# Kernel tuning notes

Measured on AMD Instinct MI355X. Metric: run time of the kernel, lower is better.

Reference implementation:

```python
"""Two-layer hybrid streaming-encoder trunk (chunk-causal).

Each layer applies three pre-RMSNorm residual sub-layers:
  1. Parallel head-group token mixing (Hymba-style). One combined input projection
     D_MODEL -> [q|k|v (stick-breaking) | GLU input (Conformer conv) | u (S5 SSM)].
     Group A: stick-breaking attention, 8 heads x 64, strictly causal, QK-norm.
     Group B: Conformer conv module on 256 channels: GLU -> causal depthwise conv (31)
              -> LayerNorm -> swish -> pointwise projection.
     Group C: S5 diagonal complex SSM, 16 channel groups x 16 channels, each group
              driving a 64-dim complex state (ZOH), associative scan, Re(Cx)+Du, GLU.
     Each branch output is RMS-normalised per group, concatenated (1024) and passed
     through one output projection.
  2. Cross-attention (4 heads x 256, QK-norm, softmax) into 256 memory tokens.
  3. Dense SwiGLU FFN (hidden 2816).
Inputs: x (BATCH, SEQ, D_MODEL), mem (BATCH, 256, D_MODEL), per-layer stacked weights.
Output: (BATCH, SEQ, D_MODEL).
"""
import math
import jax, jax.numpy as jnp
from jax import lax

D_MODEL = 1024
BATCH = 2
SEQ = 8192
DEPTH = 2

N_MEM = 256
SB_HEADS = 8
SB_HEAD_DIM = 64
SB_WIDTH = SB_HEADS * SB_HEAD_DIM
SB_BLOCK = 128
CONV_CH = 256
CONV_WIDTH = 31
SSM_CH = 256
SSM_GROUP = 16
SSM_GROUPS = SSM_CH // SSM_GROUP
SSM_STATE = 64
MIX_WIDTH = SB_WIDTH + CONV_CH + SSM_CH
IN_PROJ = 3 * SB_WIDTH + 2 * CONV_CH + SSM_CH
XA_HEADS = 4
XA_HEAD_DIM = D_MODEL // XA_HEADS
XA_WIDTH = XA_HEADS * XA_HEAD_DIM
FFN_HIDDEN = ((int(math.ceil(8 * D_MODEL / 3)) + 255) // 256) * 256
EPS = 1e-6


def rms_norm(x, g):
    xf = x.astype(jnp.float32)
    y = xf * lax.rsqrt(jnp.mean(xf * xf, axis=-1, keepdims=True) + EPS)
    return (y * g.astype(jnp.float32)).astype(x.dtype)


def layer_norm(x, g, b):
    xf = x.astype(jnp.float32)
    mu = jnp.mean(xf, axis=-1, keepdims=True)
    var = jnp.mean(jnp.square(xf - mu), axis=-1, keepdims=True)
    y = (xf - mu) * lax.rsqrt(var + EPS)
    return (y * g.astype(jnp.float32) + b.astype(jnp.float32)).astype(x.dtype)


def stick_breaking_attention(q, k, v):
    bsz, L, H, hd = q.shape
    nb = L // SB_BLOCK
    kh = k.transpose(0, 2, 1, 3)
    vh = v.transpose(0, 2, 1, 3)
    q_blocks = q.transpose(0, 2, 1, 3).reshape(bsz, H, nb, SB_BLOCK, hd).transpose(2, 0, 1, 3, 4)
    key_pos = jnp.arange(L)
    scale = hd ** -0.5

    def one_block(args):
        qb, blk = args
        z = jnp.einsum('bhqd,bhkd->bhqk', qb, kh).astype(jnp.float32) * scale
        q_pos = blk * SB_BLOCK + jnp.arange(SB_BLOCK)
        mask = key_pos[None, :] < q_pos[:, None]
        log_1mb = jnp.where(mask, jax.nn.log_sigmoid(-z), 0.0)
        later = lax.cumsum(log_1mb, axis=3, reverse=True) - log_1mb
        w = jnp.where(mask, jnp.exp(jax.nn.log_sigmoid(z) + later), 0.0)
        return jnp.einsum('bhqk,bhkd->bhqd', w.astype(vh.dtype), vh)

    out = lax.map(one_block, (q_blocks, jnp.arange(nb)))
    return out.transpose(1, 0, 3, 2, 4).reshape(bsz, L, H * hd)


def conformer_conv(u2, dw_w, dw_b, ln_g, ln_b, pw2_w):
    a, b = jnp.split(u2, 2, axis=-1)
    h = a * jax.nn.sigmoid(b)
    h = lax.conv_general_dilated(
        h, dw_w[:, None, :].astype(h.dtype), window_strides=(1,),
        padding=((CONV_WIDTH - 1, 0),), dimension_numbers=('NWC', 'WIO', 'NWC'),
        feature_group_count=CONV_CH) + dw_b
    h = jax.nn.silu(layer_norm(h, ln_g, ln_b))
    return h @ pw2_w


def s5_ssm(u, lam_re, lam_im, log_dt, b_re, b_im, c_re, c_im, d, glu_w):
    bsz, L, _ = u.shape
    f32 = jnp.float32
    uf = u.astype(f32).reshape(bsz, L, SSM_GROUPS, SSM_GROUP)
    lr, li = lam_re.astype(f32), lam_im.astype(f32)
    dt = jnp.exp(log_dt.astype(f32))[:, None]
    mag = jnp.exp(lr * dt)
    ar, ai = mag * jnp.cos(li * dt), mag * jnp.sin(li * dt)
    den = lr * lr + li * li
    fr = ((ar - 1.0) * lr + ai * li) / den
    fi = (ai * lr - (ar - 1.0) * li) / den
    br, bi = b_re.astype(f32), b_im.astype(f32)
    bbr = fr[..., None] * br - fi[..., None] * bi
    bbi = fr[..., None] * bi + fi[..., None] * br
    bu_r = jnp.einsum('blgh,gph->blgp', uf, bbr)
    bu_i = jnp.einsum('blgh,gph->blgp', uf, bbi)
    shape = bu_r.shape
    a_r = jnp.broadcast_to(ar, shape)
    a_i = jnp.broadcast_to(ai, shape)

    def combine(e1, e2):
        a1r, a1i, b1r, b1i = e1
        a2r, a2i, b2r, b2i = e2
        return (a2r * a1r - a2i * a1i,
                a2r * a1i + a2i * a1r,
                a2r * b1r - a2i * b1i + b2r,
                a2r * b1i + a2i * b1r + b2i)

    _, _, xr, xi = lax.associative_scan(combine, (a_r, a_i, bu_r, bu_i), axis=1)
    y = (jnp.einsum('blgp,ghp->blgh', xr, c_re.astype(f32))
         - jnp.einsum('blgp,ghp->blgh', xi, c_im.astype(f32)))
    y = y.reshape(bsz, L, SSM_CH) + d.astype(f32) * uf.reshape(bsz, L, SSM_CH)
    y = y.astype(u.dtype)
    ya, yb = jnp.split(y @ glu_w, 2, axis=-1)
    return ya * jax.nn.sigmoid(yb)


def memory_cross_attention(h, m, wq, wk, wv, q_g, k_g, wo):
    bsz, L, _ = h.shape
    q = rms_norm((h @ wq).reshape(bsz, L, XA_HEADS, XA_HEAD_DIM), q_g)
    k = rms_norm((m @ wk).reshape(bsz, N_MEM, XA_HEADS, XA_HEAD_DIM), k_g)
    v = (m @ wv).reshape(bsz, N_MEM, XA_HEADS, XA_HEAD_DIM)
    s = jnp.einsum('blhd,bmhd->bhlm', q, k).astype(jnp.float32) * (XA_HEAD_DIM ** -0.5)
    p = jax.nn.softmax(s, axis=-1).astype(v.dtype)
    o = jnp.einsum('bhlm,bmhd->blhd', p, v).reshape(bsz, L, XA_WIDTH)
    return o @ wo


def setup_inputs(seed: int = 0) -> dict:
    key = jax.random.key(seed)
    ks = iter(jax.random.split(key, 40))
    f32 = jnp.float32

    def nrm(shape, scale):
        return jax.random.normal(next(ks), shape, f32) * scale

    def gain(shape):
        return 1.0 + 0.02 * jax.random.normal(next(ks), shape, f32)

    n_idx = jnp.arange(SSM_STATE, dtype=f32)
    return {
        "x": nrm((BATCH, SEQ, D_MODEL), 1.0),
        "mem": nrm((BATCH, N_MEM, D_MODEL), 1.0),
        "norm_mix_g": gain((DEPTH, D_MODEL)),
        "w_in": nrm((DEPTH, D_MODEL, IN_PROJ), D_MODEL ** -0.5),
        "sb_q_norm_g": gain((DEPTH, SB_HEAD_DIM)),
        "sb_k_norm_g": gain((DEPTH, SB_HEAD_DIM)),
        "conv_dw_w": nrm((DEPTH, CONV_WIDTH, CONV_CH), CONV_WIDTH ** -0.5),
        "conv_dw_b": nrm((DEPTH, CONV_CH), 0.02),
        "conv_ln_g": gain((DEPTH, CONV_CH)),
        "conv_ln_b": nrm((DEPTH, CONV_CH), 0.02),
        "conv_pw2_w": nrm((DEPTH, CONV_CH, CONV_CH), CONV_CH ** -0.5),
        "ssm_lam_re": -0.5 * jnp.exp(nrm((DEPTH, SSM_GROUPS, SSM_STATE), 0.05)),
        "ssm_lam_im": jnp.pi * n_idx * jnp.exp(nrm((DEPTH, SSM_GROUPS, SSM_STATE), 0.01)),
        "ssm_log_dt": jax.random.uniform(next(ks), (DEPTH, SSM_GROUPS), f32,
                                         math.log(1e-3), math.log(1e-1)),
        "ssm_b_re": nrm((DEPTH, SSM_GROUPS, SSM_STATE, SSM_GROUP), (2 * SSM_GROUP) ** -0.5),
        "ssm_b_im": nrm((DEPTH, SSM_GROUPS, SSM_STATE, SSM_GROUP), (2 * SSM_GROUP) ** -0.5),
        "ssm_c_re": nrm((DEPTH, SSM_GROUPS, SSM_GROUP, SSM_STATE), (2 * SSM_STATE) ** -0.5),
        "ssm_c_im": nrm((DEPTH, SSM_GROUPS, SSM_GROUP, SSM_STATE), (2 * SSM_STATE) ** -0.5),
        "ssm_d": nrm((DEPTH, SSM_CH), 1.0),
        "ssm_glu_w": nrm((DEPTH, SSM_CH, 2 * SSM_CH), SSM_CH ** -0.5),
        "branch_norm_g": gain((DEPTH, MIX_WIDTH)),
        "w_out": nrm((DEPTH, MIX_WIDTH, D_MODEL), MIX_WIDTH ** -0.5),
        "norm_xa_g": gain((DEPTH, D_MODEL)),
        "norm_mem_g": gain((DEPTH, D_MODEL)),
        "xa_wq": nrm((DEPTH, D_MODEL, XA_WIDTH), D_MODEL ** -0.5),
        "xa_wk": nrm((DEPTH, D_MODEL, XA_WIDTH), D_MODEL ** -0.5),
        "xa_wv": nrm((DEPTH, D_MODEL, XA_WIDTH), D_MODEL ** -0.5),
        "xa_q_norm_g": gain((DEPTH, XA_HEAD_DIM)),
        "xa_k_norm_g": gain((DEPTH, XA_HEAD_DIM)),
        "xa_wo": nrm((DEPTH, XA_WIDTH, D_MODEL), XA_WIDTH ** -0.5),
        "norm_ffn_g": gain((DEPTH, D_MODEL)),
        "ffn_w_in": nrm((DEPTH, D_MODEL, 2 * FFN_HIDDEN), D_MODEL ** -0.5),
        "ffn_w_out": nrm((DEPTH, FFN_HIDDEN, D_MODEL), FFN_HIDDEN ** -0.5),
    }


def reference(x, mem, norm_mix_g, w_in, sb_q_norm_g, sb_k_norm_g, conv_dw_w, conv_dw_b,
              conv_ln_g, conv_ln_b, conv_pw2_w, ssm_lam_re, ssm_lam_im, ssm_log_dt,
              ssm_b_re, ssm_b_im, ssm_c_re, ssm_c_im, ssm_d, ssm_glu_w, branch_norm_g,
              w_out, norm_xa_g, norm_mem_g, xa_wq, xa_wk, xa_wv, xa_q_norm_g, xa_k_norm_g,
              xa_wo, norm_ffn_g, ffn_w_in, ffn_w_out):
    bsz, L, _ = x.shape
    s1 = SB_WIDTH
    s2 = 2 * SB_WIDTH
    s3 = 3 * SB_WIDTH
    s4 = s3 + 2 * CONV_CH
    for l in range(DEPTH):
        h = rms_norm(x, norm_mix_g[l])
        p = h @ w_in[l]
        q = rms_norm(p[..., :s1].reshape(bsz, L, SB_HEADS, SB_HEAD_DIM), sb_q_norm_g[l])
        k = rms_norm(p[..., s1:s2].reshape(bsz, L, SB_HEADS, SB_HEAD_DIM), sb_k_norm_g[l])
        v = p[..., s2:s3].reshape(bsz, L, SB_HEADS, SB_HEAD_DIM)
        o_sb = stick_breaking_attention(q, k, v)
        o_conv = conformer_conv(p[..., s3:s4], conv_dw_w[l], conv_dw_b[l],
                                conv_ln_g[l], conv_ln_b[l], conv_pw2_w[l])
        o_ssm = s5_ssm(p[..., s4:], ssm_lam_re[l], ssm_lam_im[l], ssm_log_dt[l],
                       ssm_b_re[l], ssm_b_im[l], ssm_c_re[l], ssm_c_im[l],
                       ssm_d[l], ssm_glu_w[l])
        g = branch_norm_g[l]
        mixed = jnp.concatenate([
            rms_norm(o_sb, g[:SB_WIDTH]),
            rms_norm(o_conv, g[SB_WIDTH:SB_WIDTH + CONV_CH]),
            rms_norm(o_ssm, g[SB_WIDTH + CONV_CH:]),
        ], axis=-1)
        x = x + mixed @ w_out[l]
        hx = rms_norm(x, norm_xa_g[l])
        hm = rms_norm(mem, norm_mem_g[l])
        x = x + memory_cross_attention(hx, hm, xa_wq[l], xa_wk[l], xa_wv[l],
                                       xa_q_norm_g[l], xa_k_norm_g[l], xa_wo[l])
        hf = rms_norm(x, norm_ffn_g[l])
        gate, up = jnp.split(hf @ ffn_w_in[l], 2, axis=-1)
        x = x + (jax.nn.silu(gate) * up) @ ffn_w_out[l]
    return x
```

## Files before the change

### kernel.hip

```cpp
#include <hip/hip_runtime.h>
#include <hip/hip_cooperative_groups.h>
#include <cstdio>
#include <cstdint>
namespace cg = cooperative_groups;

#define LAS __attribute__((address_space(3)))
typedef unsigned short bf16_t;
typedef short bf16x8 __attribute__((ext_vector_type(8)));
typedef short s16x4 __attribute__((ext_vector_type(4)));
typedef float f32x4 __attribute__((ext_vector_type(4)));
typedef float f32x2 __attribute__((ext_vector_type(2)));
typedef float f32x16 __attribute__((ext_vector_type(16)));
typedef unsigned u32x4 __attribute__((ext_vector_type(4)));
typedef unsigned u32x2 __attribute__((ext_vector_type(2)));

constexpr int BATCH = 2, SEQ = 8192, DM = 1024, M = BATCH * SEQ, DEPTH = 2;
constexpr int NIN = 2304, FFH = 2816, NMEM = 256;
constexpr float EPS = 1e-6f;
constexpr float LOG2E = 1.4426950408889634f;
constexpr int NWAVES = 8;

constexpr size_t MiB = 1u << 20;
constexpr size_t WS_SS = 0;
constexpr size_t WS_BAR = 768 * 1024;
// ... 647 lines not shown
    const int qb = task & 255, h = (task >> 8) & 7, b = task >> 11;
    const size_t rowbase = (size_t)b * SEQ; const int q0 = qb * 32;
    bf16x8 qf[4];
    { const bf16_t* qp = Q + (rowbase + q0 + r32) * 512 + h * 64 + hi * 8;
#pragma unroll
      for (int ks = 0; ks < 4; ++ks) qf[ks] = *(const bf16x8*)(qp + ks * 16); }
    f32x16 o0, o1;
#pragma unroll
    for (int r = 0; r < 16; ++r) { o0[r] = 0.f; o1[r] = 0.f; }
    float R = 0.f;
    const bf16_t* vt = Vt + (size_t)(b * 8 + h) * 64 * SEQ;
    for (int k0 = q0; k0 >= 0; k0 -= 32) {
        const bf16_t* kp = Kb + (rowbase + k0 + r32) * 512 + h * 64 + hi * 8;
        bf16x8 kf[4];
#pragma unroll
        for (int ks = 0; ks < 4; ++ks) kf[ks] = *(const bf16x8*)(kp + ks * 16);
        s16x4 vlo[2][2], vhi[2][2];
#pragma unroll
        for (int j = 0; j < 2; ++j)
#pragma unroll
            for (int db = 0; db < 2; ++db) { const bf16_t* vp = vt + (size_t)(32 * db + r32) * SEQ + k0 + 16 * j + 4 * hi; vlo[j][db] = *(const s16x4*)vp; vhi[j][db] = *(const s16x4*)(vp + 8); }
        f32x16 s;
#pragma unroll
        for (int r = 0; r < 16; ++r) s[r] = 0.f;
#pragma unroll
        for (int ks = 0; ks < 4; ++ks) s = MFMA32(kf[ks], qf[ks], s);
        const bool diag = (k0 == q0);
        float Lr[16];
#pragma unroll
        for (int r = 0; r < 16; ++r) {
            const float z = s[r];
            float Lv = fminf(-z, 0.f) - lg2(1.f + ex2(-fabsf(z)));
            if (diag && crow(r, hi) >= r32) Lv = 0.f;
            Lr[r] = Lv;
        }
        float tot[4], oth[4], pr[4];
#pragma unroll
        for (int G = 0; G < 4; ++G) { Lr[4 * G + 2] += Lr[4 * G + 3]; Lr[4 * G + 1] += Lr[4 * G + 2]; Lr[4 * G] += Lr[4 * G + 1]; tot[G] = Lr[4 * G]; }
#pragma unroll
        for (int G = 0; G < 4; ++G) { oth[G] = xshfl<32>(tot[G]); pr[G] = tot[G] + oth[G]; }
        float off[4];
        { const float sp3 = 0.f, sp2 = pr[3], sp1 = sp2 + pr[2], sp0 = sp1 + pr[1];
          off[3] = sp3 + R; off[2] = sp2 + R; off[1] = sp1 + R; off[0] = sp0 + R;
          if (hi == 0) { off[0] += oth[0]; off[1] += oth[1]; off[2] += oth[2]; off[3] += oth[3]; }
          R += sp0 + pr[0]; }
        float w[16];
#pragma unroll
        for (int r = 0; r < 16; ++r) { float wv = ex2(s[r] + Lr[r] + off[r >> 2]); if (diag && crow(r, hi) >= r32) wv = 0.f; w[r] = wv; }
        bf16x8 pa[2];
#pragma unroll
        for (int j = 0; j < 2; ++j) { u32x4 p; p.x = cvt_pk_bf16(w[8 * j], w[8 * j + 1]); p.y = cvt_pk_bf16(w[8 * j + 2], w[8 * j + 3]); p.z = cvt_pk_bf16(w[8 * j + 4], w[8 * j + 5]); p.w = cvt_pk_bf16(w[8 * j + 6], w[8 * j + 7]); pa[j] = __builtin_bit_cast(bf16x8, p); }
#pragma unroll
        for (int j = 0; j < 2; ++j) {
            const bf16x8 v0 = (bf16x8){vlo[j][0][0], vlo[j][0][1], vlo[j][0][2], vlo[j][0][3], vhi[j][0][0], vhi[j][0][1], vhi[j][0][2], vhi[j][0][3]};
            const bf16x8 v1 = (bf16x8){vlo[j][1][0], vlo[j][1][1], vlo[j][1][2], vlo[j][1][3], vhi[j][1][0], vhi[j][1][1], vhi[j][1][2], vhi[j][1][3]};
            o0 = MFMA32(pa[j], v0, o0); o1 = MFMA32(pa[j], v1, o1);
        }
        if (__all(R < -34.f)) break;
    }
#pragma unroll
    for (int r = 0; r < 16; ++r) {
        const size_t row = rowbase + q0 + crow(r, hi);
        MIX[row * 1024 + h * 64 + r32] = f2bf(o0[r]);
        MIX[row * 1024 + h * 64 + 32 + r32] = f2bf(o1[r]);
        float ss = o0[r] * o0[r] + o1[r] * o1[r];
        ss += xshfl<1>(ss); ss += xshfl<2>(ss); ss += xshfl<4>(ss); ss += xshfl<8>(ss); ss += xshfl<16>(ss);
        if (r32 == 0 && do_atomic) atomicAdd(ss_sb + row, ss);
    }
}

__device__ __forceinline__ void conv_task(int task, const bf16_t* HC, const LAS float* wlds, const float* dw_b, const float* ln_g, const float* ln_b, bf16_t* AC, int lane) {
    const int row0 = task * 4, t0 = row0 & (SEQ - 1);
    float acc[4][4];
    { const f32x4 bv = *(const f32x4*)(dw_b + 4 * lane);
#pragma unroll
      for (int tt = 0; tt < 4; ++tt) { acc[tt][0] = bv.x; acc[tt][1] = bv.y; acc[tt][2] = bv.z; acc[tt][3] = bv.w; } }
    u32x2 hv[34];
#pragma unroll
    for (int rr = 0; rr < 34; ++rr) {
        const int t = t0 - 30 + rr;
        u32x2 w = (u32x2){0u, 0u};
        if (t >= 0) w = *(const u32x2*)(HC + (size_t)(row0 - 30 + rr) * 256 + 4 * lane);
        hv[rr] = w;
    }
#pragma unroll
    for (int j = 0; j < 31; ++j) {
        const f32x4 wj = *(const LAS f32x4*)(wlds + j * 256 + 4 * lane);
#pragma unroll
        for (int tt = 0; tt < 4; ++tt) {
            const u32x2 w = hv[tt + j];
            acc[tt][0] += wj.x * bflo(w.x); acc[tt][1] += wj.y * bfhi(w.x); acc[tt][2] += wj.z * bflo(w.y); acc[tt][3] += wj.w * bfhi(w.y);
        }
    }
    const f32x4 gv = *(const f32x4*)(ln_g + 4 * lane), bv2 = *(const f32x4*)(ln_b + 4 * lane);
#pragma unroll
    for (int tt = 0; tt < 4; ++tt) {
        const float mean = wave_sum((acc[tt][0] + acc[tt][1]) + (acc[tt][2] + acc[tt][3])) * (1.f / 256.f);
        const float d0 = acc[tt][0] - mean, d1 = acc[tt][1] - mean, d2 = acc[tt][2] - mean, d3 = acc[tt][3] - mean;
        const float var = wave_sum((d0 * d0 + d1 * d1) + (d2 * d2 + d3 * d3)) * (1.f / 256.f);
        const float rstd = __builtin_amdgcn_rsqf(var + EPS);
        float y0 = d0 * rstd * gv.x + bv2.x, y1 = d1 * rstd * gv.y + bv2.y, y2 = d2 * rstd * gv.z + bv2.z, y3 = d3 * rstd * gv.w + bv2.w;
        y0 *= sigmoidf_(y0); y1 *= sigmoidf_(y1); y2 *= sigmoidf_(y2); y3 *= sigmoidf_(y3);
        u32x2 w; w.x = cvt_pk_bf16(y0, y1); w.y = cvt_pk_bf16(y2, y3);
        *(u32x2*)(AC + (size_t)(row0 + tt) * 256 + 4 * lane) = w;
    }
}

struct SsmW { const float *lam_re, *lam_im, *log_dt, *b_re, *b_im, *c_re, *c_im, *dsk; };
__device__ __forceinline__ u32x4 pack8(const float* v) { u32x4 w; w.x = cvt_pk_bf16(v[0], v[1]); w.y = cvt_pk_bf16(v[2], v[3]); w.z = cvt_pk_bf16(v[4], v[5]); w.w = cvt_pk_bf16(v[6], v[7]); return w; }
template <bool PASSC>
__device__ __forceinline__ void ssm_task(int task, const SsmW& W, const bf16_t* U, f32x2* SST, bf16_t* YS, LAS unsigned char* wl, int lane) {
    const int g = (task >> 7) & 15, b = task >> 11;
    const int c = b ? 127 - (task & 127) : (task & 127);
    const size_t tok0 = (size_t)b * SEQ + c * 64;
    LAS unsigned char* BU = wl;
    LAS unsigned char* xb = wl + 8320;
    const int hh = lane & 15, kq = lane >> 4;
    const float lr = W.lam_re[g * 64 + lane], li = W.lam_im[g * 64 + lane], dt = __expf(W.log_dt[g]);
    const float mag = __expf(lr * dt);
    float sn, cs; { const float ang = li * dt; const float kk = rintf(ang * 0.15915494309189535f); float rr = fmaf(-kk, 6.28125f, ang); rr = fmaf(-kk, 1.9353071795864769e-3f, rr); sn = __sinf(rr); cs = __cosf(rr); }
    const float ar = mag * cs, ai = mag * sn;
    const float den = lr * lr + li * li;
    const float fr = ((ar - 1.f) * lr + ai * li) / den, fi = (ai * lr - (ar - 1.f) * li) / den;
    {
        float bbr[16], bbi[16];
        const f32x4* brp = (const f32x4*)(W.b_re + (size_t)(g * 64 + lane) * 16); const f32x4* bip = (const f32x4*)(W.b_im + (size_t)(g * 64 + lane) * 16);
#pragma unroll
        for (int q = 0; q < 4; ++q) { const f32x4 br = brp[q], bi = bip[q];
#pragma unroll
            for (int j = 0; j < 4; ++j) { bbr[4 * q + j] = fr * br[j] - fi * bi[j]; bbi[4 * q + j] = fr * bi[j] + fi * br[j]; } }
        LAS u32x4* t = (LAS u32x4*)(BU + lane * 64);
        t[0] = pack8(bbr); t[1] = pack8(bbr + 8); t[2] = pack8(bbi); t[3] = pack8(bbi + 8);
    }
    asm volatile("s_waitcnt lgkmcnt(0)" ::: "memory");
    const bf16x8 zfrag = (bf16x8){0, 0, 0, 0, 0, 0, 0, 0};
    bf16x8 bfr[8];
#pragma unroll
    for (int nb = 0; nb < 8; ++nb) bfr[nb] = (kq < 2) ? *(const LAS bf16x8*)(BU + (16 * nb + hh) * 32 + kq * 16) : zfrag;
    bf16x8 cf[4];
    if (PASSC) {
#pragma unroll
        for (int ks = 0; ks < 4; ++ks) {
            const int p0 = 16 * ks + 4 * kq;
            const f32x4 cre = *(const f32x4*)(W.c_re + (size_t)(g * 16 + hh) * 64 + p0), cim = *(const f32x4*)(W.c_im + (size_t)(g * 16 + hh) * 64 + p0);
            u32x4 cw; cw.x = cvt_pk_bf16(cre[0], -cim[0]); cw.y = cvt_pk_bf16(cre[1], -cim[1]); cw.z = cvt_pk_bf16(cre[2], -cim[2]); cw.w = cvt_pk_bf16(cre[3], -cim[3]);
            cf[ks] = __builtin_bit_cast(bf16x8, cw);
        }
    }
    float xr = 0.f, xi = 0.f;
    if (PASSC) {
        float tr = ar, ti = ai;
#pragma unroll
        for (int i = 0; i < 6; ++i) { const float nr = tr * tr - ti * ti, ni = 2.f * tr * ti; tr = nr; ti = ni; }
        const f32x2* sp = SST + ((size_t)(b * 16 + g) * 128) * 64 + lane;
        for (int j0 = 0; j0 < c; j0 += 16) {
            f32x2 sv[16];
#pragma unroll
            for (int q = 0; q < 16; ++q) sv[q] = (j0 + q < c) ? sp[(size_t)(j0 + q) * 64] : (f32x2){0.f, 0.f};
#pragma unroll
            for (int q = 0; q < 16; ++q) if (j0 + q < c) { const float nr = tr * xr - ti * xi + sv[q].x, ni = tr * xi + ti * xr + sv[q].y; xr = nr; xi = ni; }
        }
    }
    const float dk = PASSC ? W.dsk[g * 16 + hh] : 0.f;
    asm volatile("s_waitcnt lgkmcnt(0)" ::: "memory");
#pragma unroll 1
    for (int blk = 0; blk < 4; ++blk) {
        const bf16_t* ub = U + (tok0 + blk * 16) * 256 + g * 16;
        bf16x8 af = zfrag;
        if (kq < 2) af = *(const bf16x8*)(ub + (size_t)hh * 256 + kq * 8);
#pragma unroll
        for (int nb = 0; nb < 8; ++nb) {
            const f32x4 d = MFMA16(af, bfr[nb], ((f32x4){0.f, 0.f, 0.f, 0.f}));
#pragma unroll
            for (int i = 0; i < 4; ++i) *(LAS float*)(BU + (4 * kq + i) * 520 + (16 * nb + hh) * 4) = d[i];
        }
        asm volatile("s_waitcnt lgkmcnt(0)" ::: "memory");
#pragma unroll
        for (int s = 0; s < 16; ++s) {
            const f32x2 bu = *(const LAS f32x2*)(BU + s * 520 + 8 * lane);
            const float nr = ar * xr - ai * xi + bu.x, ni = ar * xi + ai * xr + bu.y; xr = nr; xi = ni;
            if (PASSC) *(LAS unsigned*)(xb + s * 272 + 4 * lane) = cvt_pk_bf16(xr, xi);
        }
        if (PASSC) {
            asm volatile("s_waitcnt lgkmcnt(0)" ::: "memory");
            f32x4 y = (f32x4){0.f, 0.f, 0.f, 0.f};
#pragma unroll
            for (int ks = 0; ks < 4; ++ks) { const bf16x8 a0 = *(const LAS bf16x8*)(xb + hh * 272 + 64 * ks + 16 * kq); y = MFMA16(a0, cf[ks], y); }
#pragma unroll
            for (int i = 0; i < 4; ++i) {
                const size_t e = (size_t)(4 * kq + i) * 256 + hh;
                YS[(tok0 + blk * 16) * 256 + g * 16 + e] = f2bf(y[i] + dk * bf2f(ub[e]));
            }
        }
        asm volatile("s_waitcnt lgkmcnt(0)" ::: "memory");
    }
    if (!PASSC) SST[((size_t)(b * 16 + g) * 128 + c) * 64 + lane] = (f32x2){xr, xi};
}

template <bool PASSC>
__device__ __forceinline__ void ssm_task_old(int task, const SsmW& W, const bf16_t* U, f32x2* SST, bf16_t* YS, LAS unsigned char* wl, int lane) {
    const int c = task & 127, g = (task >> 7) & 15, b = task >> 11;
    const size_t tok0 = (size_t)b * SEQ + c * 64;
    LAS float* uL = (LAS float*)wl;
    LAS unsigned char* xb = wl + 4096;
    {
        const u32x4* up = (const u32x4*)(U + (tok0 + lane) * 256 + g * 16);
        const u32x4 w0 = up[0], w1 = up[1];
        LAS f32x4* d = (LAS f32x4*)(uL + lane * 16);
        d[0] = (f32x4){bflo(w0.x), bfhi(w0.x), bflo(w0.y), bfhi(w0.y)}; d[1] = (f32x4){bflo(w0.z), bfhi(w0.z), bflo(w0.w), bfhi(w0.w)};
        d[2] = (f32x4){bflo(w1.x), bfhi(w1.x), bflo(w1.y), bfhi(w1.y)}; d[3] = (f32x4){bflo(w1.z), bfhi(w1.z), bflo(w1.w), bfhi(w1.w)};
    }
    const float lr = W.lam_re[g * 64 + lane], li = W.lam_im[g * 64 + lane], dt = __expf(W.log_dt[g]);
    const float mag = __expf(lr * dt);
    float sn, cs; { const float ang = li * dt; const float kq = rintf(ang * 0.15915494309189535f); float rr = fmaf(-kq, 6.28125f, ang); rr = fmaf(-kq, 1.9353071795864769e-3f, rr); sn = __sinf(rr); cs = __cosf(rr); }
    const float ar = mag * cs, ai = mag * sn;
    const float den = lr * lr + li * li;
    const float fr = ((ar - 1.f) * lr + ai * li) / den, fi = (ai * lr - (ar - 1.f) * li) / den;
    float bbr[16], bbi[16];
    { const f32x4* brp = (const f32x4*)(W.b_re + (size_t)(g * 64 + lane) * 16); const f32x4* bip = (const f32x4*)(W.b_im + (size_t)(g * 64 + lane) * 16);
#pragma unroll
      for (int q = 0; q < 4; ++q) { const f32x4 br = brp[q], bi = bip[q];
#pragma unroll
          for (int j = 0; j < 4; ++j) { bbr[4 * q + j] = fr * br[j] - fi * bi[j]; bbi[4 * q + j] = fr * bi[j] + fi * br[j]; } } }
    float xr = 0.f, xi = 0.f;
    if (PASSC) {
        float tr = ar, ti = ai;
#pragma unroll
        for (int i = 0; i < 6; ++i) { const float nr = tr * tr - ti * ti, ni = 2.f * tr * ti; tr = nr; ti = ni; }
        const f32x2* sp = SST + ((size_t)(b * 16 + g) * 128) * 64 + lane;
        for (int j0 = 0; j0 < c; j0 += 16) {
            f32x2 sv[16];
#pragma unroll
            for (int q = 0; q < 16; ++q) sv[q] = (j0 + q < c) ? sp[(size_t)(j0 + q) * 64] : (f32x2){0.f, 0.f};
#pragma unroll
            for (int q = 0; q < 16; ++q) if (j0 + q < c) { const float nr = tr * xr - ti * xi + sv[q].x, ni = tr * xi + ti * xr + sv[q].y; xr = nr; xi = ni; }
        }
    }
    asm volatile("s_waitcnt lgkmcnt(0)" ::: "memory");
#pragma unroll 1
    for (int half = 0; half < 2; ++half) {
#pragma unroll 4
        for (int s = 0; s < 32; ++s) {
            const LAS f32x4* ur = (const LAS f32x4*)(uL + (half * 32 + s) * 16);
            float br_ = 0.f, bi_ = 0.f;
#pragma unroll
            for (int q = 0; q < 4; ++q) { const f32x4 uv = ur[q];
#pragma unroll
                for (int j = 0; j < 4; ++j) { br_ = fmaf(bbr[4 * q + j], uv[j], br_); bi_ = fmaf(bbi[4 * q + j], uv[j], bi_); } }
            const float nr = ar * xr - ai * xi + br_, ni = ar * xi + ai * xr + bi_; xr = nr; xi = ni;
            if (PASSC) *(LAS unsigned*)(xb + s * 272 + 4 * lane) = cvt_pk_bf16(xr, xi);
        }
        if (PASSC) {
            asm volatile("s_waitcnt lgkmcnt(0)" ::: "memory");
            const int hh = lane & 15, kq = lane >> 4;
            f32x4 y0 = (f32x4){0.f, 0.f, 0.f, 0.f}, y1 = y0;
#pragma unroll
            for (int ks = 0; ks < 4; ++ks) {
                const int p0 = 16 * ks + 4 * kq;
                const f32x4 cre = *(const f32x4*)(W.c_re + (size_t)(g * 16 + hh) * 64 + p0), cim = *(const f32x4*)(W.c_im + (size_t)(g * 16 + hh) * 64 + p0);
                u32x4 cw; cw.x = cvt_pk_bf16(cre[0], -cim[0]); cw.y = cvt_pk_bf16(cre[1], -cim[1]); cw.z = cvt_pk_bf16(cre[2], -cim[2]); cw.w = cvt_pk_bf16(cre[3], -cim[3]);
                const bf16x8 cf = __builtin_bit_cast(bf16x8, cw);
                const bf16x8 a0 = *(const LAS bf16x8*)(xb + (lane & 15) * 272 + 64 * ks + 16 * kq);
                const bf16x8 a1 = *(const LAS bf16x8*)(xb + (16 + (lane & 15)) * 272 + 64 * ks + 16 * kq);
                y0 = MFMA16(a0, cf, y0); y1 = MFMA16(a1, cf, y1);
            }
            const float dk = W.dsk[g * 16 + hh];
#pragma unroll
            for (int i = 0; i < 4; ++i) {
                const int s0 = 4 * kq + i, s1 = 16 + 4 * kq + i;
                const float v0 = y0[i] + dk * uL[(half * 32 + s0) * 16 + hh], v1 = y1[i] + dk * uL[(half * 32 + s1) * 16 + hh];
                YS[(tok0 + half * 32 + s0) * 256 + g * 16 + hh] = f2bf(v0);
                YS[(tok0 + half * 32 + s1) * 256 + g * 16 + hh] = f2bf(v1);
            }
            asm volatile("s_waitcnt lgkmcnt(0)" ::: "memory");
        }
    }
    if (!PASSC) SST[((size_t)(b * 16 + g) * 128 + c) * 64 + lane] = (f32x2){xr, xi};
}

__device__ __forceinline__ void knorm_task(int task, const float* kraw, const float* kg_all, const float* qg_all, bf16_t* KP, int lane) {
    const int head = task & 3, row = (task >> 2) & 511, lay = task >> 11;
    const f32x4 v = *(const f32x4*)(kraw + ((size_t)lay * 512 + row) * 1024 + head * 256 + 4 * lane);
    const float ss = wave_sum((v.x * v.x + v.y * v.y) + (v.z * v.z + v.w * v.w));
    const float rs = __builtin_amdgcn_rsqf(ss * (1.f / 256.f) + EPS);
    const f32x4 kg = *(const f32x4*)(kg_all + lay * 256 + 4 * lane), qg = *(const f32x4*)(qg_all + lay * 256 + 4 * lane);
    const int b = row >> 8, mt = row & 255;
    u32x2 w; w.x = cvt_pk_bf16(v.x * rs * kg.x * qg.x, v.y * rs * kg.y * qg.y); w.y = cvt_pk_bf16(v.z * rs * kg.z * qg.z, v.w * rs * kg.w * qg.w);
    *(u32x2*)(KP + ((size_t)((lay * 2 + b) * 4 + head) * 256 + mt) * 256 + 4 * lane) = w;
}

__device__ __forceinline__ void xa_task(int task, const bf16_t* XQ, const bf16_t* KPl, const bf16_t* VTMl, bf16_t* XO, int lane) {
    const int r32 = lane & 31, hi = lane >> 5;
    const int qb = task & 255, head = (task >> 8) & 3, b = task >> 10;
    const size_t rowbase = (size_t)b * SEQ; const int q0 = qb * 32;
    float ssq = 0.f;
    const bf16_t* qp = XQ + (rowbase + q0 + r32) * 1024 + head * 256 + hi * 8;
#pragma unroll
    for (int ks = 0; ks < 16; ++ks) { const bf16x8 qv = *(const bf16x8*)(qp + ks * 16);
#pragma unroll
        for (int j = 0; j < 8; ++j) { const float f = bf2f((unsigned short)qv[j]); ssq += f * f; } }
    ssq += xshfl<32>(ssq);
    const float rq = __builtin_amdgcn_rsqf(ssq * (1.f / 256.f) + EPS) * (0.0625f * LOG2E);
    const bf16_t* kbase = KPl + ((size_t)(b * 4 + head) * 256 + r32) * 256 + hi * 8;
    f32x16 sc[8];
#pragma unroll
    for (int kb = 0; kb < 8; ++kb) {
        f32x16 s;
#pragma unroll
        for (int r = 0; r < 16; ++r) s[r] = 0.f;
#pragma unroll
        for (int ks = 0; ks < 16; ++ks) { const bf16x8 kf = *(const bf16x8*)(kbase + (size_t)kb * 32 * 256 + ks * 16); const bf16x8 qv = *(const bf16x8*)(qp + ks * 16); s = MFMA32(kf, qv, s); }
        sc[kb] = s * rq;
        asm volatile("" ::: "memory");
    }
    float mx = -3.0e38f;
#pragma unroll
    for (int kb = 0; kb < 8; ++kb)
#pragma unroll
        for (int r = 0; r < 16; ++r) mx = fmaxf(mx, sc[kb][r]);
    mx = fmaxf(mx, xshfl<32>(mx));
    float sum = 0.f;
#pragma unroll
    for (int kb = 0; kb < 8; ++kb)
#pragma unroll
        for (int r = 0; r < 16; ++r) { const float p = ex2(sc[kb][r] - mx); sc[kb][r] = p; sum += p; }
    sum += xshfl<32>(sum);
    const float inv = __builtin_amdgcn_rcpf(sum);
    bf16x8 pa[8][2];
#pragma unroll
    for (int kb = 0; kb < 8; ++kb)
#pragma unroll
        for (int j = 0; j < 2; ++j) { u32x4 p; p.x = cvt_pk_bf16(sc[kb][8 * j] * inv, sc[kb][8 * j + 1] * inv); p.y = cvt_pk_bf16(sc[kb][8 * j + 2] * inv, sc[kb][8 * j + 3] * inv);
            p.z = cvt_pk_bf16(sc[kb][8 * j + 4] * inv, sc[kb][8 * j + 5] * inv); p.w = cvt_pk_bf16(sc[kb][8 * j + 6] * inv, sc[kb][8 * j + 7] * inv); pa[kb][j] = __builtin_bit_cast(bf16x8, p); }
    const bf16_t* vbase = VTMl + ((size_t)(b * 4 + head) * 256 + r32) * 256 + 4 * hi;
#pragma unroll 1
    for (int db = 0; db < 8; ++db) {
        f32x16 o;
#pragma unroll
        for (int r = 0; r < 16; ++r) o[r] = 0.f;
        const bf16_t* vp = vbase + (size_t)db * 32 * 256;
#pragma unroll
        for (int kb = 0; kb < 8; ++kb)
#pragma unroll
            for (int j = 0; j < 2; ++j) {
                const s16x4 lo = *(const s16x4*)(vp + kb * 32 + 16 * j), hi4 = *(const s16x4*)(vp + kb * 32 + 16 * j + 8);
                const bf16x8 vf = (bf16x8){lo[0], lo[1], lo[2], lo[3], hi4[0], hi4[1], hi4[2], hi4[3]};
                o = MFMA32(pa[kb][j], vf, o);
            }
#pragma unroll
        for (int r = 0; r < 16; ++r) XO[(rowbase + q0 + crow(r, hi)) * 1024 + head * 256 + db * 32 + r32] = f2bf(o[r]);
    }
}

#define XB_TMO      128
#define XB_XCNT(j)  (256  + 64 * (j))
#define XB_XSUB(j)  (1280 + 64 * (j))
#define XB_XGEN(j)  (2304 + 64 * (j))
#define XB_TOP      3328
#define XB_TOPGEN   3392
#define XCD_BAR_WORDS 3456
#define XB_SPIN_CAP (1u << 18)

__device__ __forceinline__ unsigned xb_ld(unsigned* p)              { return __hip_atomic_load(p, __ATOMIC_RELAXED, __HIP_MEMORY_SCOPE_AGENT); }
__device__ __forceinline__ unsigned xb_add(unsigned* p, unsigned v) { return __hip_atomic_fetch_add(p, v, __ATOMIC_RELAXED, __HIP_MEMORY_SCOPE_AGENT); }
__device__ __forceinline__ unsigned xb_xcc_id() { return (unsigned)__builtin_amdgcn_s_getreg((3 << 11) | 20) & 0xFu; }
#define XB_SPIN(cond, bar) do { unsigned _sp = 0; while (cond) { __builtin_amdgcn_s_sleep(1); \
    if ((++_sp & 255u) == 0u) { if (xb_ld(&(bar)[XB_TMO])) break; if (_sp > XB_SPIN_CAP) { atomicAdd(&(bar)[XB_TMO], 1u); break; } } } } while (0)

struct XcdBarrier {
    unsigned* bar; unsigned x;
    volatile LAS unsigned* st;
};

__device__ __forceinline__ XcdBarrier xcd_barrier_post(unsigned* bar, volatile LAS unsigned* st) {
    XcdBarrier b; b.bar = bar; b.x = xb_xcc_id(); b.st = st;
    if (threadIdx.x == 0) (void)xb_add(&bar[XB_XCNT(b.x)], 1u);
    return b;
}
__device__ __forceinline__ void xcd_barrier_complete(unsigned* bar, unsigned x, unsigned& nloc, unsigned& nx) {
    const unsigned G = gridDim.x * gridDim.y * gridDim.z;
    unsigned sum, cnt, mine, sp = 0u;
    for (;;) {
        sum = 0u; cnt = 0u; mine = 0u;
#pragma unroll
        for (unsigned j = 0; j < 16; ++j) { const unsigned c = xb_ld(&bar[XB_XCNT(j)]); sum += c; cnt += (c > 0u) ? 1u : 0u; mine = (j == x) ? c : mine; }
        if (sum == G) break;
        __builtin_amdgcn_s_sleep(1);
        if ((++sp & 255u) == 0u) { if (xb_ld(&bar[XB_TMO])) break; if (sp > XB_SPIN_CAP) { atomicAdd(&bar[XB_TMO], 1u); break; } }
    }
    nloc = mine > 0u ? mine : 1u; nx = cnt > 0u ? cnt : 1u;
}

__device__ __forceinline__ void xcd_barrier(const XcdBarrier& b) {
    asm volatile("s_waitcnt vmcnt(0)" ::: "memory");
    __syncthreads();
    if (threadIdx.x == 0) {
        unsigned* bar = b.bar;
        __builtin_amdgcn_s_waitcnt(0);
        unsigned nloc = b.st[0], nx = b.st[1];
        if (nloc == 0u) { xcd_barrier_complete(bar, b.x, nloc, nx); b.st[0] = nloc; b.st[1] = nx; }
        const unsigned old = xb_add(&bar[XB_XSUB(b.x)], 1u);
        const unsigned gen = old / nloc;
        if (old + 1u == (gen + 1u) * nloc) {
            __builtin_amdgcn_fence(__ATOMIC_RELEASE, "agent");
            asm volatile("s_waitcnt vmcnt(0)" ::: "memory");
            const unsigned og = xb_add(&bar[XB_TOP], 1u);
            const unsigned tg = og / nx;
            if (og + 1u == (tg + 1u) * nx) xb_add(&bar[XB_TOPGEN], 1u);
            else XB_SPIN(xb_ld(&bar[XB_TOPGEN]) == tg, bar);
            __builtin_amdgcn_fence(__ATOMIC_ACQUIRE, "agent");
            xb_add(&bar[XB_XGEN(b.x)], 1u);
            asm volatile("s_waitcnt vmcnt(0)" ::: "memory");
        } else {
            XB_SPIN(xb_ld(&bar[XB_XGEN(b.x)]) == gen, bar);
            __builtin_amdgcn_fence(__ATOMIC_ACQUIRE, "agent");
            asm volatile("s_waitcnt vmcnt(0)" ::: "memory");
        }
    }
    __syncthreads();
}


#ifndef REP_SYNC
#define REP_SYNC 0
#endif
#ifndef REP_PRO
#define REP_PRO 0
#endif
#ifndef REP_XA
#define REP_XA 0
#endif
#ifndef REP_SB
#define REP_SB 0
#endif
#ifndef REP_CONV
#define REP_CONV 0
#endif
#ifndef REP_SSMA
#define REP_SSMA 0
#endif
#ifndef REP_PA
#define REP_PA 0
#endif
#ifndef REP_PJ
#define REP_PJ 0
#endif
#ifndef REP_PC
#define REP_PC 0
#endif
#define GSYNC() do { xcd_barrier(xbar); for (int r_ = 0; r_ < REP_SYNC; ++r_) xcd_barrier(xbar); } while (0)
__global__ void __launch_bounds__(NWAVES * 64, 2) fwd_kernel(KArgs a) {
    extern __shared__ __attribute__((aligned(16))) unsigned char lds_raw[];
    LAS unsigned char* lds = (LAS unsigned char*)lds_raw;
    cg::grid_group grid = cg::this_grid();
    const int wave = __builtin_amdgcn_readfirstlane((int)threadIdx.x >> 6);
    const int G = gridDim.x, vcu = (G % 8 == 0) ? ((int)blockIdx.x % 8) * (G / 8) + (int)blockIdx.x / 8 : (int)blockIdx.x;
    const int gw = vcu * NWAVES + wave, NGW = G * NWAVES;
#define PHASE_PTRS() unsigned char* ws = argp(lds, 34); const int ln = lane_id_asm(); int gwl = launder_i(gw); (void)ln; (void)gwl; unsigned char* wl = ws + WS_W + (size_t)l * WL_STRIDE; (void)wl; \
    bf16_t* XB = (bf16_t*)(ws + WS_XB); bf16_t* Qb = (bf16_t*)(ws + WS_Q); bf16_t* Kb = (bf16_t*)(ws + WS_K); bf16_t* Vt = (bf16_t*)(ws + WS_VT); \
    bf16_t* HC = (bf16_t*)(ws + WS_HC); bf16_t* Ub = (bf16_t*)(ws + WS_U); bf16_t* AC = (bf16_t*)(ws + WS_AC); bf16_t* YS = (bf16_t*)(ws + WS_YS); \
    float* KRAW = (float*)(ws + WS_KRAW); bf16_t* HF = (bf16_t*)(ws + WS_HF); bf16_t* MIX = (bf16_t*)(ws + WS_MIX); bf16_t* XO = (bf16_t*)AOUT(); \
    f32x2* SST = (f32x2*)(ws + WS_SST); bf16_t* KP = (bf16_t*)(ws + WS_KP); bf16_t* VTM = (bf16_t*)(ws + WS_VTM); bf16_t* HMN = (bf16_t*)(ws + WS_HMN); \
    (void)XB; (void)Qb; (void)Kb; (void)Vt; (void)HC; (void)Ub; (void)AC; (void)YS; (void)KRAW; (void)HF; (void)MIX; (void)XO; (void)SST; (void)KP; (void)VTM; (void)HMN;

    if (threadIdx.x < 2) ((volatile LAS unsigned*)(lds + XBST_OFF))[threadIdx.x] = 0u;
    __syncthreads();
    XcdBarrier xbar = xcd_barrier_post((unsigned*)(a.ws + WS_BAR), (volatile LAS unsigned*)(lds + XBST_OFF));
    if (threadIdx.x == 0) {
        volatile LAS unsigned long long* ap = (volatile LAS unsigned long long*)(lds + ARGS_OFF);
#pragma unroll
        for (int i = 0; i < 33; ++i) ap[i] = (unsigned long long)a.in[i];
        ap[33] = (unsigned long long)a.out; ap[34] = (unsigned long long)a.ws;
    }
#ifndef SKIP_PRO
    __syncthreads();
    for (int r_ = 0; r_ <= REP_PRO; ++r_) prologue(a, lds, gw, NGW, wave, lane_id_asm());
#endif
    __syncthreads();
    if (a.ws == nullptr) grid.sync();
    GSYNC();

    for (int l = 0; l < DEPTH; ++l) {
        {
            PHASE_PTRS();
            pg8::Sched S; S.A0 = (const char*)XB; S.B0 = (const char*)(wl + WL_IN); S.nM0 = M / 256; S.nN0 = NIN / 256;
            S.A1 = (const char*)HMN; S.B1 = (const char*)(ws + WS_WKV); S.nM1 = 2; S.nN1 = 16; S.np = (l == 0) ? 2 : 1; S.K = DM; S.G = G; S.c = launder_i(blockIdx.x);
            EpiIn E{ws, l, AIN(4) + l * 64, AIN(5) + l * 64};
#if !defined(SKIP_GEMM) && (!defined(GSEL) || (GSEL & 1))
            for (int r_ = 0; r_ < REP_PA; ++r_) pg8::gemm_phase(lds, S, E, wave);
            pg8::gemm_phase(lds, S, E, wave);
#endif
            if (l == 0) {
                const int first = (G > 96) ? 96 : 0, nb = G - first;
                if ((int)blockIdx.x >= first) {
                    const int ln5 = lane_id_asm(); LAS float* scr = (LAS float*)(lds + wave * 16384);
                    for (int d = ((int)blockIdx.x - first) * NWAVES + wave; d < CI_DSPLIT; d += nb * NWAVES) convert_deferred(lds, ws, d, scr, ln5);
                }
            }
        }
        GSYNC();
        {
            PHASE_PTRS();
            #ifndef SKIP_SB
            { const float* dw = AIN(6) + l * 31 * 256; const int tl = wave * 64 + ln;
              for (int i = tl; i < 31 * 64; i += NWAVES * 64) ((LAS f32x4*)lds)[i] = ((const f32x4*)dw)[i];
              __syncthreads(); }
            for (int r_ = 0; r_ <= REP_SB; ++r_) { const int ln1 = lane_id_asm(); for (int t = gwl; t < 4096; t += NGW) sb_task(t, Qb, Kb, Vt, MIX, SSP(l, SS_SB), ln1, r_ == 0); }
#endif
#ifndef SKIP_CONV
            for (int r_ = 0; r_ <= REP_CONV; ++r_) { const int ln2 = lane_id_asm(); for (int t = gwl; t < M / 4; t += NGW) conv_task(t, HC, (const LAS float*)lds, AIN(7) + l * 256, AIN(8) + l * 256, AIN(9) + l * 256, AC, ln2); }
#endif
            __syncthreads();
            SsmW W{AIN(11) + l * 1024, AIN(12) + l * 1024, AIN(13) + l * 16, AIN(14) + (size_t)l * 16384, AIN(15) + (size_t)l * 16384, AIN(16) + (size_t)l * 16384, AIN(17) + (size_t)l * 16384, AIN(18) + l * 256};
#ifndef SKIP_SSM
            for (int r_ = 0; r_ <= REP_SSMA; ++r_) { const int ln3 = lane_id_asm(); for (int t = gwl; t < 4096; t += NGW) ssm_task_old<false>(t, W, Ub, SST, YS, lds + wave * 16384, ln3); }
#endif
            if (l == 0) { const int ln4 = lane_id_asm(); for (int t = gwl; t < 4096; t += NGW) knorm_task(t, KRAW, AIN(28), AIN(27), KP, ln4); }
        }
        GSYNC();
        {
            PHASE_PTRS();
            SsmW W{AIN(11) + l * 1024, AIN(12) + l * 1024, AIN(13) + l * 16, AIN(14) + (size_t)l * 16384, AIN(15) + (size_t)l * 16384, AIN(16) + (size_t)l * 16384, AIN(17) + (size_t)l * 16384, AIN(18) + l * 256};
#ifndef SKIP_SSM
            for (int r_ = 0; r_ <= REP_PC; ++r_) for (int t = gwl; t < 4096; t += NGW) ssm_task<true>(t, W, Ub, SST, YS, lds + wave * 16384, ln);
#endif
        }
        GSYNC();
        {
            PHASE_PTRS();
            pg8::Sched S; S.A0 = (const char*)AC; S.B0 = (const char*)(wl + WL_PW2); S.nM0 = M / 256; S.nN0 = 1;
            S.A1 = (const char*)YS; S.B1 = (const char*)(wl + WL_GLU); S.nM1 = M / 256; S.nN1 = 2; S.np = 2; S.K = 256; S.G = G; S.c = launder_i(blockIdx.x);
            EpiPwGlu E{ws, l};
#if !defined(SKIP_GEMM) && (!defined(GSEL) || (GSEL & 2))
            pg8::gemm_phase(lds, S, E, wave);
#endif
        }
        GSYNC();
        {
            PHASE_PTRS();
            pg8::Sched S; S.A0 = (const char*)MIX; S.B0 = (const char*)(wl + WL_OUT); S.nM0 = M / 256; S.nN0 = 4; S.A1 = nullptr; S.B1 = nullptr; S.nM1 = 0; S.nN1 = 0; S.np = 1; S.K = DM; S.G = G; S.c = launder_i(blockIdx.x);
            EpiRes E{nullptr, ws, l * 6 + SS_XA, (const LAS float*)(lds + EX_OFF)};
            { pg8::Unit u0; const int tl = wave * 64 + ln;
              if (S.next(0, u0) && tl < 256) {
                  const int row = u0.pm * 256 + tl;
                  const float r1 = __builtin_amdgcn_rsqf(SSP(l, SS_SB)[row] * (1.f / 512.f) + EPS), r2 = __builtin_amdgcn_rsqf(SSP(l, SS_CONV)[row] * (1.f / 256.f) + EPS), r3 = __builtin_amdgcn_rsqf(SSP(l, SS_SSM)[row] * (1.f / 256.f) + EPS);
                  LAS float* fac = (LAS float*)(lds + EX_OFF) + tl * 4;
                  fac[0] = r1 / r2; fac[1] = r2 / r3; fac[2] = r3; }
              __syncthreads(); }
#if !defined(SKIP_GEMM) && (!defined(GSEL) || (GSEL & 4))
            pg8::gemm_phase(lds, S, E, wave, pg8::HookMix{(const LAS float*)(lds + EX_OFF)});
#endif
        }
        GSYNC();
        {
            PHASE_PTRS();
            pg8::Sched S; S.A0 = (const char*)XB; S.B0 = (const char*)(wl + WL_Q); S.nM0 = M / 256; S.nN0 = 4; S.A1 = nullptr; S.B1 = nullptr; S.nM1 = 0; S.nN1 = 0; S.np = 1; S.K = DM; S.G = G; S.c = launder_i(blockIdx.x);
            EpiQ E{ws, l};
#if !defined(SKIP_GEMM) && (!defined(GSEL) || (GSEL & 8))
            pg8::gemm_phase(lds, S, E, wave);
#endif
        }
        if (launder_i(G) != 256) { GSYNC(); }
        else {
            asm volatile("s_waitcnt vmcnt(0)" ::: "memory"); __syncthreads();
            if (threadIdx.x == 0) { __builtin_amdgcn_fence(__ATOMIC_ACQUIRE, "agent"); asm volatile("s_waitcnt vmcnt(0)" ::: "memory"); }
            __syncthreads();
        }
// ... 82 lines not shown
```

Measured before the change: 1.289 ms.

## Pre-combine SSM chunk states in pairs to halve the serial carry chain

In pass A of the S5 scan, each odd chunk task also combines its end state with the preceding even chunk's state using A^64 and writes the pair-combined state to a separate workspace region. Task indexing is remapped so even chunks run before odd ones. Pass C then walks half as many carry states using the squared transition (A^128), plus one odd tail chunk, which cuts the serial complex recurrence and its global loads. The pairing depends on the even chunk's write being visible without an explicit barrier, which relies on the new task ordering. The barrier code also moves the XCD index into a scalar register.

```diff
diff --git a/kernel.hip b/kernel.hip
--- a/kernel.hip
+++ b/kernel.hip
@@ -823,14 +823,17 @@
         float tr = ar, ti = ai;
 #pragma unroll
         for (int i = 0; i < 6; ++i) { const float nr = tr * tr - ti * ti, ni = 2.f * tr * ti; tr = nr; ti = ni; }
-        const f32x2* sp = SST + ((size_t)(b * 16 + g) * 128) * 64 + lane;
-        for (int j0 = 0; j0 < c; j0 += 16) {
+        const f32x2* sl = SST + lane;
+        const size_t POFF = (WS_XL - WS_SST) / sizeof(f32x2), so = (size_t)(b * 16 + g) * 128 * 64, po = POFF + (size_t)(b * 16 + g) * 64 * 64;
+        const int np = c >> 1; const float tr2 = tr * tr - ti * ti, ti2 = 2.f * tr * ti;
+        for (int j0 = 0; j0 < np; j0 += 16) {
             f32x2 sv[16];
 #pragma unroll
-            for (int q = 0; q < 16; ++q) sv[q] = (j0 + q < c) ? sp[(size_t)(j0 + q) * 64] : (f32x2){0.f, 0.f};
-#pragma unroll
-            for (int q = 0; q < 16; ++q) if (j0 + q < c) { const float nr = tr * xr - ti * xi + sv[q].x, ni = tr * xi + ti * xr + sv[q].y; xr = nr; xi = ni; }
-        }
+            for (int q = 0; q < 16; ++q) sv[q] = (j0 + q < np) ? sl[po + (size_t)(j0 + q) * 64] : (f32x2){0.f, 0.f};
+#pragma unroll
+            for (int q = 0; q < 16; ++q) if (j0 + q < np) { const float nr = tr2 * xr - ti2 * xi + sv[q].x, ni = tr2 * xi + ti2 * xr + sv[q].y; xr = nr; xi = ni; }
+        }
+        if (c & 1) { const f32x2 s = sl[so + (size_t)(c - 1) * 64]; const float nr = tr * xr - ti * xi + s.x, ni = tr * xi + ti * xr + s.y; xr = nr; xi = ni; }
     }
     const float dk = PASSC ? W.dsk[g * 16 + hh] : 0.f;
     asm volatile("s_waitcnt lgkmcnt(0)" ::: "memory");
@@ -870,7 +873,7 @@
 
 template <bool PASSC>
 __device__ __forceinline__ void ssm_task_old(int task, const SsmW& W, const bf16_t* U, f32x2* SST, bf16_t* YS, LAS unsigned char* wl, int lane) {
-    const int c = task & 127, g = (task >> 7) & 15, b = task >> 11;
+    const int c = PASSC ? (task & 127) : 2 * (task & 63) + (task >> 11), g = PASSC ? (task >> 7) & 15 : (task >> 6) & 15, b = PASSC ? task >> 11 : (task >> 10) & 1;
     const size_t tok0 = (size_t)b * SEQ + c * 64;
     LAS float* uL = (LAS float*)wl;
     LAS unsigned char* xb = wl + 4096;
@@ -946,7 +949,18 @@
             asm volatile("s_waitcnt lgkmcnt(0)" ::: "memory");
         }
     }
-    if (!PASSC) SST[((size_t)(b * 16 + g) * 128 + c) * 64 + lane] = (f32x2){xr, xi};
+    if (!PASSC) {
+        f32x2* sp = SST + ((size_t)(b * 16 + g) * 128 + c) * 64 + lane;
+        *sp = (f32x2){xr, xi};
+        if ((c & 1) && launder_i(1)) {
+            asm volatile("s_waitcnt vmcnt(0)" ::: "memory");
+            const f32x2 s0 = *(sp - 64);
+            float tr = ar, ti = ai;
+#pragma unroll
+            for (int i = 0; i < 6; ++i) { const float nr = tr * tr - ti * ti, ni = 2.f * tr * ti; tr = nr; ti = ni; }
+            ((f32x2*)((unsigned char*)SST + (WS_XL - WS_SST)))[((size_t)(b * 16 + g) * 64 + (c >> 1)) * 64 + lane] = (f32x2){tr * s0.x - ti * s0.y + xr, tr * s0.y + ti * s0.x + xi};
+        }
+    }
 }
 
 __device__ __forceinline__ void knorm_task(int task, const float* kraw, const float* kg_all, const float* qg_all, bf16_t* KP, int lane) {
@@ -1067,10 +1081,11 @@
     __syncthreads();
     if (threadIdx.x == 0) {
         unsigned* bar = b.bar;
+        unsigned bx = (unsigned)__builtin_amdgcn_readfirstlane((int)b.x); asm volatile("" : "+s"(bx));
         __builtin_amdgcn_s_waitcnt(0);
         unsigned nloc = b.st[0], nx = b.st[1];
-        if (nloc == 0u) { xcd_barrier_complete(bar, b.x, nloc, nx); b.st[0] = nloc; b.st[1] = nx; }
-        const unsigned old = xb_add(&bar[XB_XSUB(b.x)], 1u);
+        if (nloc == 0u) { xcd_barrier_complete(bar, bx, nloc, nx); b.st[0] = nloc; b.st[1] = nx; }
+        const unsigned old = xb_add(&bar[XB_XSUB(bx)], 1u);
         const unsigned gen = old / nloc;
         if (old + 1u == (gen + 1u) * nloc) {
             __builtin_amdgcn_fence(__ATOMIC_RELEASE, "agent");
@@ -1080,10 +1095,10 @@
             if (og + 1u == (tg + 1u) * nx) xb_add(&bar[XB_TOPGEN], 1u);
             else XB_SPIN(xb_ld(&bar[XB_TOPGEN]) == tg, bar);
             __builtin_amdgcn_fence(__ATOMIC_ACQUIRE, "agent");
-            xb_add(&bar[XB_XGEN(b.x)], 1u);
+            xb_add(&bar[XB_XGEN(bx)], 1u);
             asm volatile("s_waitcnt vmcnt(0)" ::: "memory");
         } else {
-            XB_SPIN(xb_ld(&bar[XB_XGEN(b.x)]) == gen, bar);
+            XB_SPIN(xb_ld(&bar[XB_XGEN(bx)]) == gen, bar);
             __builtin_amdgcn_fence(__ATOMIC_ACQUIRE, "agent");
             asm volatile("s_waitcnt vmcnt(0)" ::: "memory");
         }
```

After: 1.285 ms. About the same (-0.3%).
